# Kernel tuning notes

Measured on AMD Instinct MI355X. Metric: run time of the kernel, lower is better.

## Reference

```python
import math
import jax, jax.numpy as jnp
from jax import lax

D_MODEL = 1024
BATCH = 8
SEQ = 2048
DEPTH = 1
DEC_BATCH = 32
DEC_SEQ = 1
PAST_LEN = 16384
PAGE_SIZE = 128

PLE_DIM = 256
GDN_HEADS = 8
GDN_DK = 64
GDN_DV = 64
GDN_WIDTH = GDN_HEADS * GDN_DV
GDN_QK_DIM = GDN_HEADS * GDN_DK
CONV_WIDTH = 4
CONV_DIM = 2 * GDN_QK_DIM + GDN_WIDTH
GDN_CHUNK = 64
MLA_HEADS = 8
MLA_NOPE = 64
MLA_ROPE = 32
MLA_VDIM = 64
MLA_QK = MLA_NOPE + MLA_ROPE
MLA_WIDTH = MLA_HEADS * MLA_VDIM
Q_LORA = 384
KV_LORA = 256
ROPE_THETA = 10000.0
ATTN_SCALE = MLA_QK ** -0.5
Q_BLOCK = 128
MIX_WIDTH = GDN_WIDTH + MLA_WIDTH
D_FF = -(-8 * D_MODEL // (3 * 256)) * 256
IN_SPLITS = (CONV_DIM, CONV_DIM + GDN_HEADS, CONV_DIM + 2 * GDN_HEADS,
             CONV_DIM + 2 * GDN_HEADS + GDN_WIDTH,
             CONV_DIM + 2 * GDN_HEADS + GDN_WIDTH + Q_LORA)
IN_DIM = IN_SPLITS[-1] + KV_LORA + MLA_ROPE
EPS = 1e-6


def rmsnorm(x, g):
    xf = x.astype(jnp.float32)
    y = xf * lax.rsqrt(jnp.mean(xf * xf, axis=-1, keepdims=True) + EPS)
    return (y * g.astype(jnp.float32)).astype(x.dtype)


def l2norm(x):
    xf = x.astype(jnp.float32)
    return xf * lax.rsqrt(jnp.sum(xf * xf, axis=-1, keepdims=True) + EPS)


def rope_tables(pos):
    half = MLA_ROPE // 2
    inv_freq = ROPE_THETA ** (-jnp.arange(half, dtype=jnp.float32) / half)
    ang = pos.astype(jnp.float32)[:, None] * inv_freq[None, :]
    return jnp.cos(ang), jnp.sin(ang)


def apply_rope(x, cos, sin):
    extra = x.ndim - 3
    c = cos.reshape(cos.shape[:1] + (1,) * extra + cos.shape[1:])
    s = sin.reshape(sin.shape[:1] + (1,) * extra + sin.shape[1:])
    xf = x.astype(jnp.float32)
    half = MLA_ROPE // 2
    x1, x2 = xf[..., :half], xf[..., half:]
    return jnp.concatenate([x1 * c - x2 * s, x1 * s + x2 * c], axis=-1).astype(x.dtype)


def split_in(z):
    return jnp.split(z, list(IN_SPLITS), axis=-1)


def causal_conv(ext, w):
    s = ext.shape[1] - (CONV_WIDTH - 1)
    y = ext[:, 0:s] * w[0]
    for j in range(1, CONV_WIDTH):
        y = y + ext[:, j:j + s] * w[j]
    return jax.nn.silu(y)


def gdn_prep(conv_out, a, b, a_log, dt_bias):
    bsz, s, _ = conv_out.shape
    q = l2norm(conv_out[..., :GDN_QK_DIM].reshape(bsz, s, GDN_HEADS, GDN_DK)) * (GDN_DK ** -0.5)
    k = l2norm(conv_out[..., GDN_QK_DIM:2 * GDN_QK_DIM].reshape(bsz, s, GDN_HEADS, GDN_DK))
    v = conv_out[..., 2 * GDN_QK_DIM:].reshape(bsz, s, GDN_HEADS, GDN_DV).astype(jnp.float32)
    g = -jnp.exp(a_log.astype(jnp.float32)) * jax.nn.softplus(a.astype(jnp.float32) + dt_bias.astype(jnp.float32))
    beta = jax.nn.sigmoid(b.astype(jnp.float32))
    return q, k, v, g, beta


def gdn_chunked(q, k, v, g, beta):
    bsz, s, h, dk = k.shape
    dv = v.shape[-1]
    c = GDN_CHUNK
    n = s // c

    def to_chunks(t):
        return jnp.moveaxis(t.reshape((bsz, n, c, h) + t.shape[3:]), 3, 1)

    q, k, v, g, beta = [to_chunks(t) for t in (q, k, v, g, beta)]
    gc = jnp.cumsum(g, axis=-1)
    tril = jnp.tril(jnp.ones((c, c), bool))
    strict = jnp.tril(jnp.ones((c, c), bool), -1)
    decay = jnp.exp(jnp.where(tril, gc[..., :, None] - gc[..., None, :], -jnp.inf))
    kb = k * beta[..., None]
    vb = v * beta[..., None]
    a_mat = jnp.where(strict, jnp.einsum('bhncd,bhnsd->bhncs', kb, k) * decay, 0.0)
    eye = jnp.eye(c, dtype=jnp.float32)
    t_inv = lax.linalg.triangular_solve(a_mat + eye, jnp.broadcast_to(eye, a_mat.shape), left_side=True, lower=True)
    u = t_inv @ vb
    w = t_inv @ (kb * jnp.exp(gc)[..., None])
    qk = jnp.einsum('bhncd,bhnsd->bhncs', q, k) * decay
    xs = tuple(jnp.moveaxis(t, 2, 0) for t in (q, k, u, w, gc, qk))

    def step(state, inp):
        q_c, k_c, u_c, w_c, g_c, qk_c = inp
        v_new = u_c - jnp.einsum('bhcd,bhde->bhce', w_c, state)
        o = jnp.einsum('bhcd,bhde->bhce', q_c * jnp.exp(g_c)[..., None], state) + jnp.einsum('bhcs,bhse->bhce', qk_c, v_new)
        g_last = g_c[..., -1]
        state = state * jnp.exp(g_last)[..., None, None] + jnp.einsum(
            'bhcd,bhce->bhde', k_c * jnp.exp(g_last[..., None] - g_c)[..., None], v_new)
        return state, o

    s0 = jnp.zeros((bsz, h, dk, dv), jnp.float32)
    s_fin, o = lax.scan(step, s0, xs)
    o = jnp.moveaxis(o, 0, 2).reshape(bsz, h, s, dv).transpose(0, 2, 1, 3)
    return o, s_fin


def gdn_recurrent(q, k, v, g, beta, s0):
    xs = tuple(jnp.moveaxis(t, 1, 0) for t in (q, k, v, g, beta))

    def step(state, inp):
        q_t, k_t, v_t, g_t, b_t = inp
        state = state * jnp.exp(g_t)[..., None, None]
        delta = (v_t - jnp.einsum('bhd,bhde->bhe', k_t, state)) * b_t[..., None]
        state = state + jnp.einsum('bhd,bhe->bhde', k_t, delta)
        return state, jnp.einsum('bhd,bhde->bhe', q_t, state)

    s_fin, o = lax.scan(step, s0.astype(jnp.float32), xs)
    return jnp.moveaxis(o, 0, 1), s_fin


def gdn_output(o, z, g_out):
    bsz, s = o.shape[:2]
    gate = jax.nn.silu(z.astype(jnp.float32).reshape(bsz, s, GDN_HEADS, GDN_DV))
    return (rmsnorm(o, g_out) * gate).reshape(bsz, s, GDN_WIDTH)


def mla_project(qa, kva, cos, sin, g_q_a, w_q_b, g_q_nope, g_q_rope, g_kv_a, g_k_rope):
    bsz, s = qa.shape[:2]
    q = (rmsnorm(qa, g_q_a) @ w_q_b).reshape(bsz, s, MLA_HEADS, MLA_QK)
    q_nope = rmsnorm(q[..., :MLA_NOPE], g_q_nope)
    q_rope = apply_rope(rmsnorm(q[..., MLA_NOPE:], g_q_rope), cos, sin)
    c_kv = rmsnorm(kva[..., :KV_LORA], g_kv_a)
    k_rope = apply_rope(rmsnorm(kva[..., KV_LORA:], g_k_rope), cos, sin)
    return q_nope, q_rope, c_kv, k_rope


def mla_expand(c_kv, w_kv_b, g_k_nope):
    kv = (c_kv @ w_kv_b).reshape(c_kv.shape[:-1] + (MLA_HEADS, MLA_NOPE + MLA_VDIM))
    return rmsnorm(kv[..., :MLA_NOPE], g_k_nope), kv[..., MLA_NOPE:]


def mla_prompt_attention(q_nope, q_rope, k_nope, k_rope, v):
    bsz, s, h, _ = q_nope.shape
    nb = s // Q_BLOCK
    qn = jnp.moveaxis(q_nope.reshape(bsz, nb, Q_BLOCK, h, MLA_NOPE), 1, 0)
    qr = jnp.moveaxis(q_rope.reshape(bsz, nb, Q_BLOCK, h, MLA_ROPE), 1, 0)
    key_pos = jnp.arange(s)
    kn = k_nope.astype(jnp.float32)
    kr = k_rope.astype(jnp.float32)
    vf = v.astype(jnp.float32)

    def block(args):
        qn_b, qr_b, i = args
        sc = (jnp.einsum('bqhd,bkhd->bhqk', qn_b.astype(jnp.float32), kn)
              + jnp.einsum('bqhd,bkd->bhqk', qr_b.astype(jnp.float32), kr)) * ATTN_SCALE
        qpos = i * Q_BLOCK + jnp.arange(Q_BLOCK)
        sc = jnp.where(qpos[:, None] >= key_pos[None, :], sc, -jnp.inf)
        p = jax.nn.softmax(sc, axis=-1)
        return jnp.einsum('bhqk,bkhd->bqhd', p, vf)

    o = lax.map(block, (qn, qr, jnp.arange(nb)))
    return jnp.moveaxis(o, 0, 1).reshape(bsz, s, h * MLA_VDIM)


def mla_sample_attention(q_nope, q_rope, ckv_new, kr_new, ckv_pool, kr_pool, page_table, w_kv_b, g_k_nope):
    bsz, t, h, _ = q_nope.shape
    qn = q_nope.astype(jnp.float32)
    qr = q_rope.astype(jnp.float32)

    def scores(k_nope, k_rope):
        return (jnp.einsum('bqhd,bkhd->bhqk', qn, k_nope.astype(jnp.float32))
                + jnp.einsum('bqhd,bkd->bhqk', qr, k_rope.astype(jnp.float32))) * ATTN_SCALE

    kn, vv = mla_expand(ckv_new, w_kv_b, g_k_nope)
    causal = jnp.tril(jnp.ones((t, t), bool))
    sc = jnp.where(causal, scores(kn, kr_new), -jnp.inf)
    m = sc.max(axis=-1)
    p = jnp.exp(sc - m[..., None])
    l = p.sum(axis=-1)
    acc = jnp.einsum('bhqk,bkhd->bhqd', p, vv.astype(jnp.float32))

    def page_step(carry, pages):
        m, l, acc = carry
        kn_p, v_p = mla_expand(ckv_pool[pages], w_kv_b, g_k_nope)
        sc_p = scores(kn_p, kr_pool[pages])
        m_new = jnp.maximum(m, sc_p.max(axis=-1))
        alpha = jnp.exp(m - m_new)
        p_p = jnp.exp(sc_p - m_new[..., None])
        l = l * alpha + p_p.sum(axis=-1)
        acc = acc * alpha[..., None] + jnp.einsum('bhqk,bkhd->bhqd', p_p, v_p.astype(jnp.float32))
        return (m_new, l, acc), None

    (m, l, acc), _ = lax.scan(page_step, (m, l, acc), page_table.T)
    o = acc / l[..., None]
    return o.transpose(0, 2, 1, 3).reshape(bsz, t, h * MLA_VDIM)


def layer_tail(h, o_mix, p, w_o, g_ffn, w_ffn_gate, w_ffn_up, w_ffn_down, g_ple, w_ple_gate, w_ple_proj):
    h = h + o_mix.astype(h.dtype) @ w_o
    u = rmsnorm(h, g_ffn)
    h = h + (jax.nn.silu(u @ w_ffn_gate) * (u @ w_ffn_up)) @ w_ffn_down
    gate = jax.nn.sigmoid(rmsnorm(h, g_ple) @ w_ple_gate)
    return h + (p.astype(h.dtype) @ w_ple_proj) * gate


def setup_inputs(seed: int = 0) -> dict:
    key = jax.random.key(seed)
    k = jax.random.split(key, 32)

    def nrm(i, shape, scale):
        return jax.random.normal(k[i], shape, jnp.float32) * scale

    def gain(i, n):
        return 1.0 + 0.02 * jax.random.normal(k[i], (DEPTH, n), jnp.float32)

    n_pages = PAST_LEN // PAGE_SIZE
    n_used = DEC_BATCH * n_pages
    n_phys = n_used + (n_used + 3) // 4
    page_table = jax.random.permutation(k[6], n_phys)[:n_used].reshape(DEC_BATCH, n_pages).astype(jnp.int32)
    a_log = jnp.log(jax.random.uniform(k[12], (DEPTH, GDN_HEADS), jnp.float32, 1.0, 16.0))
    dt = jnp.exp(jax.random.uniform(k[13], (DEPTH, GDN_HEADS), jnp.float32, math.log(1e-3), math.log(1e-1)))
    dt_bias = dt + jnp.log(-jnp.expm1(-dt))
# ... rest of the reference not shown
```

## Files before the change

### kernel.hip

```cpp
#include <hip/hip_runtime.h>
#include <stdint.h>
#include <cstdio>
#include <hip/hip_cooperative_groups.h>
namespace cg = cooperative_groups;


__device__ __forceinline__ int otid();
#define PG8_TID() otid()
namespace pg8 {
#define PG8_LAS __attribute__((address_space(3)))
typedef unsigned short bf16_t;
typedef short bf16x8 __attribute__((ext_vector_type(8)));
typedef float f32x4 __attribute__((ext_vector_type(4)));
typedef unsigned u32x4 __attribute__((ext_vector_type(4)));
constexpr int BM = 256, BK = 64, HALF = 128, HTB = HALF * BK * 2  , STAGE_BYTES = 8 * HTB, NXCD = 8, WGM = 8;

__host__ __device__ __forceinline__ int lds_byte(int r, int c) { const int st = (r >> 4) * 2 + (c >> 5), rr = r & 15, cc = c & 31, ob = rr * 64 + cc * 2; return st * 1024 + (ob ^ (((ob >> 9) & 1) << 5)); }
__host__ __device__ __forceinline__ void stage_rc(int b, int& R, int& C) { const int st = b / 1024, sb = b % 1024, swz = sb ^ (((sb >> 9) & 1) << 5); R = (st >> 1) * 16 + swz / 64; C = (st & 1) * 32 + (swz % 64) / 2; }
__host__ __device__ __forceinline__ int perm32(int rho) { const int n = rho >> 4, i = rho & 15; return 8 * (i >> 2) + 4 * n + (i & 3); }

struct Unit { int pm, pn; };
struct Gemm { const bf16_t* A; const bf16_t* Bt; int M, N, K; };

struct StaticOrder {
// ... 1062 lines not shown
    __builtin_amdgcn_sched_barrier(0);
    {
        float U[64];
#pragma unroll
        for (int i = 0; i < 64; ++i) { U[i] = bf2f(vbase[i * 1536 + lane]) * BT[i]; }
#pragma unroll
        for (int i = 1; i < 64; ++i) {
            float su = 0.f;
#pragma unroll
            for (int j4 = 0; j4 < i; j4 += 4) {
                const float4 av = *(const float4*)(AT + i * 64 + j4);
                su += av.x * U[j4];
                if (j4 + 1 < i) su += av.y * U[j4 + 1];
                if (j4 + 2 < i) su += av.z * U[j4 + 2];
                if (j4 + 3 < i) su += av.w * U[j4 + 3];
            }
            U[i] -= su;
            __builtin_amdgcn_sched_barrier(0);
        }
        float* UTg = a.gUT() + ((size_t)u * 64 + lane) * 64;
#pragma unroll
        for (int i = 0; i < 64; i += 4) *(float4*)(UTg + 4 * ((i >> 2) ^ (lane & 15))) = (float4){U[i], U[i + 1], U[i + 2], U[i + 3]};
    }
    asm volatile("" ::: "memory");
    __builtin_amdgcn_sched_barrier(0);
    {
        float W[64];
#pragma unroll
        for (int i = 0; i < 64; ++i) { W[i] = bf2f(kbase[i * 1536 + lane]); }
        bf16_t* Kdg = a.gKd() + ((size_t)u * 64 + lane) * 64;
#pragma unroll
        for (int pc = 0; pc < 8; ++pc) {
            float t[8];
#pragma unroll
            for (int jj = 0; jj < 8; ++jj) { const int j = 32 * (pc >> 2) + 16 * (jj >> 2) + 4 * (pc & 3) + (jj & 3); t[jj] = W[j] * ED[j]; }
            u32x4 w; w.x = cvtpk(t[0], t[1]); w.y = cvtpk(t[2], t[3]); w.z = cvtpk(t[4], t[5]); w.w = cvtpk(t[6], t[7]);
            *(u32x4*)(Kdg + 8 * (pc ^ (lane & 7))) = w;
        }
#pragma unroll
        for (int i = 0; i < 64; ++i) W[i] *= BT[i] * EG[i];
#pragma unroll
        for (int i = 1; i < 64; ++i) {
            float sw = 0.f;
#pragma unroll
            for (int j4 = 0; j4 < i; j4 += 4) {
                const float4 av = *(const float4*)(AT + i * 64 + j4);
                sw += av.x * W[j4];
                if (j4 + 1 < i) sw += av.y * W[j4 + 1];
                if (j4 + 2 < i) sw += av.z * W[j4 + 2];
                if (j4 + 3 < i) sw += av.w * W[j4 + 3];
            }
            W[i] -= sw;
            __builtin_amdgcn_sched_barrier(0);
        }
        bf16_t* Wng = a.gWn() + (size_t)u * 4096; const int pp = pi_pos(lane);
#pragma unroll
        for (int i = 0; i < 64; ++i) Wng[i * 64 + (((pp >> 3) ^ (i & 7)) << 3) + (pp & 7)] = f2bf(-W[i]);
    }
    if (lane == 0) a.ggam()[u] = expf(gl);
}
__device__ __forceinline__ bf16x8 pack_acc2(const f32x4& x, const f32x4& y) {
    u32x4 w; w.x = cvtpk(x[0], x[1]); w.y = cvtpk(x[2], x[3]); w.z = cvtpk(y[0], y[1]); w.w = cvtpk(y[2], y[3]);
    return __builtin_bit_cast(bf16x8, w);
}
#define G2_SLOT 49152
__device__ __forceinline__ void g2_issue(const MK& a, size_t u, int n, LAS unsigned char* lds, int lw, int lane) {
    LAS unsigned char* dst = lds + (n % 3) * G2_SLOT;
    const char* srcs[4] = {(const char*)(a.gWn() + u * 4096), (const char*)(a.gQg() + u * 4096), (const char*)(a.gQK() + u * 4096), (const char*)(a.gKd() + u * 4096)};
#pragma unroll
    for (int m = 0; m < 4; ++m)
#pragma unroll
        for (int i = 0; i < 2; ++i) { const int piece = 2 * lw + i;
            __builtin_amdgcn_global_load_lds((const unsigned*)(srcs[m] + piece * 1024 + lane * 16), (LAS unsigned*)(dst + m * 8192 + piece * 1024), 16, 0, 0); }
    const char* us = (const char*)(a.gUT() + u * 4096);
#pragma unroll
    for (int i = 0; i < 4; ++i) { const int piece = 4 * lw + i;
        __builtin_amdgcn_global_load_lds((const unsigned*)(us + piece * 1024 + lane * 16), (LAS unsigned*)(dst + 32768 + piece * 1024), 16, 0, 0); }
}
__device__ __forceinline__ void gdn_scan_block(const MK& a, int bh, LAS unsigned char* lds) {
    const int tid = otid(), lane = tid & 63, wid = __builtin_amdgcn_readfirstlane(tid >> 6), i16 = lane & 15, q4 = lane >> 4;
    const int b = bh >> 3, h = bh & 7, sl = wid & 3;
    const bool loader = wid >= 4;
    f32x4 S[4];
#pragma unroll
    for (int mt = 0; mt < 4; ++mt) S[mt] = (f32x4){0.f, 0.f, 0.f, 0.f};
    __syncthreads();
    if (loader) { g2_issue(a, (size_t)bh * 32, 0, lds, wid - 4, lane); g2_issue(a, (size_t)bh * 32 + 1, 1, lds, wid - 4, lane); }
    for (int n = 0; n < 32; ++n) {
        if (loader) { if (n < 31) asm volatile("s_waitcnt vmcnt(12)" ::: "memory"); else asm volatile("s_waitcnt vmcnt(0)" ::: "memory"); }
        asm volatile("s_waitcnt lgkmcnt(0)" ::: "memory"); __builtin_amdgcn_s_barrier(); asm volatile("" ::: "memory");
        if (loader) { if (n + 2 < 32) g2_issue(a, (size_t)bh * 32 + n + 2, n + 2, lds, wid - 4, lane); }
        else {
            const LAS unsigned char* sb = lds + (n % 3) * G2_SLOT;
            const float gam = a.ggam()[(size_t)bh * 32 + n];
            bf16x8 Sb[2]; Sb[0] = pack_acc2(S[0], S[1]); Sb[1] = pack_acc2(S[2], S[3]);
            f32x4 Vn[4];
#pragma unroll
            for (int mt = 0; mt < 4; ++mt) Vn[mt] = *(const LAS f32x4*)(sb + 32768 + (16 * sl + i16) * 256 + 16 * ((4 * mt + q4) ^ i16));
#pragma unroll
            for (int mt = 0; mt < 4; ++mt)
#pragma unroll
                for (int ks = 0; ks < 2; ++ks) Vn[mt] = __builtin_amdgcn_mfma_f32_16x16x32_bf16(*(const LAS bf16x8*)(sb + (16 * mt + i16) * 128 + 16 * ((4 * ks + q4) ^ (i16 & 7))), Sb[ks], Vn[mt], 0, 0, 0);
            bf16x8 Vb[2]; Vb[0] = pack_acc2(Vn[0], Vn[1]); Vb[1] = pack_acc2(Vn[2], Vn[3]);
            f32x4 O[4];
#pragma unroll
            for (int mt = 0; mt < 4; ++mt) {
                O[mt] = (f32x4){0.f, 0.f, 0.f, 0.f};
#pragma unroll
                for (int ks = 0; ks < 2; ++ks) {
                    const int fo = (16 * mt + i16) * 128 + 16 * ((4 * ks + q4) ^ (i16 & 7));
                    O[mt] = __builtin_amdgcn_mfma_f32_16x16x32_bf16(*(const LAS bf16x8*)(sb + 8192 + fo), Sb[ks], O[mt], 0, 0, 0);
                    O[mt] = __builtin_amdgcn_mfma_f32_16x16x32_bf16(*(const LAS bf16x8*)(sb + 16384 + fo), Vb[ks], O[mt], 0, 0, 0);
                }
            }
#pragma unroll
            for (int mt = 0; mt < 4; ++mt) {
                S[mt] = S[mt] * gam;
#pragma unroll
                for (int ks = 0; ks < 2; ++ks) S[mt] = __builtin_amdgcn_mfma_f32_16x16x32_bf16(*(const LAS bf16x8*)(sb + 24576 + (16 * mt + i16) * 128 + 16 * ((4 * ks + q4) ^ (i16 & 7))), Vb[ks], S[mt], 0, 0, 0);
            }
            float* og = a.goraw() + ((size_t)b * SEQ + n * 64 + 4 * q4) * 512 + h * 64 + 16 * sl + i16;
#pragma unroll
            for (int mt = 0; mt < 4; ++mt)
#pragma unroll
                for (int r = 0; r < 4; ++r) og[(size_t)(16 * mt + r) * 512] = O[mt][r];
        }
    }
    if (!loader) {
        float* so = a.out + O_GSP + ((size_t)bh * 64 + 4 * q4) * 64 + 16 * sl + i16;
#pragma unroll
        for (int mt = 0; mt < 4; ++mt)
#pragma unroll
            for (int r = 0; r < 4; ++r) so[(size_t)(16 * mt + r) * 64] = S[mt][r];
    }
    __syncthreads();
}
__device__ __forceinline__ void gdn_out_token(const MK& a, int row, int lane) {
    const float* op = a.goraw() + (size_t)row * 512 + 8 * lane;
    const float4 x0 = *(const float4*)op, x1 = *(const float4*)(op + 4);
    float o[8] = {x0.x, x0.y, x0.z, x0.w, x1.x, x1.y, x1.z, x1.w}, zg[8];
    bf8_to_f32(*(const bf16x8*)(a.Z() + (size_t)row * ZW + OFF_Z + 8 * lane), zg);
    float ss = 0.f;
#pragma unroll
    for (int e = 0; e < 8; ++e) ss += o[e] * o[e];
    ss += __shfl_xor(ss, 1); ss += __shfl_xor(ss, 2); ss += __shfl_xor(ss, 4);
    const float rs = rsqrtf(ss * (1.f / 64.f) + EPSV);
    const float4 g0 = *(const float4*)(a.g_gdn_out + 8 * (lane & 7)), g1 = *(const float4*)(a.g_gdn_out + 8 * (lane & 7) + 4);
    const float gg_[8] = {g0.x, g0.y, g0.z, g0.w, g1.x, g1.y, g1.z, g1.w};
#pragma unroll
    for (int e = 0; e < 8; ++e) o[e] = o[e] * rs * gg_[e] * zg[e] * fast_sigmoid(zg[e]);
    *(bf16x8*)(a.omix() + (size_t)row * 1024 + 8 * lane) = f32_to_bf8(o);
}

#define SROW 1040
#define SSLOT (32 * SROW)
#define KR_OFF (4 * SSLOT)
#define WQ_OFF (KR_OFF + 4 * 4096)
#define QR_OFF (WQ_OFF + 2048)
#define PG_OFF (QR_OFF + 1024)
#define PT_OFF (PG_OFF + 64)
#define AL_OFF (PT_OFF + 1024)
#define SAMP_LDS_END (AL_OFF + 64)
__device__ __forceinline__ void samp_issue(const MK& a, int g, LAS unsigned char* lds, const int* PG, int wid, int lane) {
    const int phys = __builtin_amdgcn_readfirstlane(((const LAS int*)(lds + PG_OFF))[g >> 2]);
    const int tok0 = (g & 3) * 32 + 4 * wid, slot = g & 3;
    const float* cs = a.cache_ckv + ((size_t)phys * 128 + tok0) * 256 + lane * 4;
#pragma unroll
    for (int i = 0; i < 4; ++i) __builtin_amdgcn_global_load_lds((const unsigned*)(cs + i * 256), (LAS unsigned*)(lds + slot * SSLOT + (4 * wid + i) * SROW), 16, 0, 0);
    const float* ks = a.cache_krope + ((size_t)phys * 128 + tok0 + (lane >> 5)) * 32 + (lane & 31);
#pragma unroll
    for (int i = 0; i < 2; ++i) __builtin_amdgcn_global_load_lds((const unsigned*)(ks + i * 64), (LAS unsigned*)(lds + KR_OFF + slot * 4096 + (4 * wid + 2 * i) * 128), 4, 0, 0);
}
__device__ __forceinline__ void samp_attn_unit(const MK& a, int u, char* smem, LAS unsigned char* lds) {
    const int tid = otid(), lane = tid & 63, h = __builtin_amdgcn_readfirstlane(tid >> 6), i16 = lane & 15, q4 = lane >> 4;
    const int b = u >> 3, sp = u & 7;
    float* WQ = (float*)(smem + WQ_OFF);
    float* QR = (float*)(smem + QR_OFF);
    int* PG = (int*)(smem + PG_OFF);
    const float SCL = 0.14724445f;
    post_q_item(a, (NPT + b) * 8 + h, lane);
    __syncthreads();
    {
        const int h_ = tid >> 6, l_ = tid & 63, q4_ = l_ >> 4, idx = l_ & 15, d = 16 * (idx >> 2) + 4 * q4_ + (idx & 3);
        WQ[tid] = a.g_k_nope[d] * a.qh()[((size_t)(NPT + b) * 8 + h_) * 96 + d] * SCL;
        if (tid < 256) QR[tid] = a.qh()[((size_t)(NPT + b) * 8 + (tid >> 5)) * 96 + 64 + (tid & 31)] * SCL;
        if (tid < 16) PG[tid] = a.page_table[b * NPAGES + sp * 16 + tid];
    }
    bf16x8 wf[4][8];
#pragma unroll
    for (int mt = 0; mt < 4; ++mt)
#pragma unroll
        for (int ks = 0; ks < 8; ++ks) wf[mt][ks] = *(const bf16x8*)(a.WknT() + (size_t)(h * 64 + 16 * mt + i16) * 256 + 32 * ks + 8 * q4);
#pragma unroll
    for (int mt = 0; mt < 4; ++mt)
#pragma unroll
        for (int ks = 0; ks < 8; ++ks) asm volatile("" : "+v"(wf[mt][ks]));
    __syncthreads();
    samp_issue(a, 0, lds, PG, h, lane); samp_issue(a, 1, lds, PG, h, lane); samp_issue(a, 2, lds, PG, h, lane);
    const LAS float* QRl = (const LAS float*)(lds + QR_OFF) + h * 32 + 8 * q4;
    const LAS float* WQl = (const LAS float*)(lds + WQ_OFF) + (h * 4 + q4) * 16;
    float m = -INFINITY, lsum = 0.f;
    f32x4 latv[2]; latv[0] = (f32x4){0.f, 0.f, 0.f, 0.f}; latv[1] = (f32x4){0.f, 0.f, 0.f, 0.f};
    for (int g = 0; g < 64; ++g) {
        if (g <= 61) asm volatile("s_waitcnt vmcnt(12)" ::: "memory"); else if (g == 62) asm volatile("s_waitcnt vmcnt(6)" ::: "memory"); else asm volatile("s_waitcnt vmcnt(0)" ::: "memory");
        asm volatile("s_waitcnt lgkmcnt(0)" ::: "memory"); __builtin_amdgcn_s_barrier(); asm volatile("" ::: "memory");
        if (g + 3 < 64) samp_issue(a, g + 3, lds, PG, h, lane);
        const LAS float* Cs = (const LAS float*)(lds + (g & 3) * SSLOT); const LAS float* KR = (const LAS float*)(lds + KR_OFF + (g & 3) * 4096);
        float sc[2];
#pragma unroll
        for (int hf = 0; hf < 2; ++hf) {
            f32x4 acc[4];
#pragma unroll
            for (int mt = 0; mt < 4; ++mt) acc[mt] = (f32x4){0.f, 0.f, 0.f, 0.f};
            const LAS float* cp = Cs + (16 * hf + i16) * (SROW / 4) + 8 * q4;
#pragma unroll
            for (int ks = 0; ks < 8; ++ks) {
                const f32x4 f0 = *(const LAS f32x4*)(cp + 32 * ks), f1 = *(const LAS f32x4*)(cp + 32 * ks + 4);
                u32x4 w; w.x = cvtpk(f0[0], f0[1]); w.y = cvtpk(f0[2], f0[3]); w.z = cvtpk(f1[0], f1[1]); w.w = cvtpk(f1[2], f1[3]);
                const bf16x8 cf = __builtin_bit_cast(bf16x8, w);
#pragma unroll
                for (int mt = 0; mt < 4; ++mt) acc[mt] = __builtin_amdgcn_mfma_f32_16x16x32_bf16(wf[mt][ks], cf, acc[mt], 0, 0, 0);
            }
            float ss = 0.f, dot = 0.f, rd = 0.f;
#pragma unroll
            for (int mt = 0; mt < 4; ++mt) {
                const f32x4 wq = *(const LAS f32x4*)(WQl + 4 * mt);
                ss += acc[mt][0] * acc[mt][0] + acc[mt][1] * acc[mt][1] + acc[mt][2] * acc[mt][2] + acc[mt][3] * acc[mt][3];
                dot += acc[mt][0] * wq[0] + acc[mt][1] * wq[1] + acc[mt][2] * wq[2] + acc[mt][3] * wq[3];
            }
            {
                const LAS float* kp = KR + (16 * hf + i16) * 32 + 8 * q4;
                const f32x4 k0 = *(const LAS f32x4*)kp, k1 = *(const LAS f32x4*)(kp + 4), q0 = *(const LAS f32x4*)QRl, q1 = *(const LAS f32x4*)(QRl + 4);
                rd = k0[0] * q0[0] + k0[1] * q0[1] + k0[2] * q0[2] + k0[3] * q0[3] + k1[0] * q1[0] + k1[1] * q1[1] + k1[2] * q1[2] + k1[3] * q1[3];
            }
            ss += __shfl_xor(ss, 16); dot += __shfl_xor(dot, 16); rd += __shfl_xor(rd, 16);
            ss += __shfl_xor(ss, 32); dot += __shfl_xor(dot, 32); rd += __shfl_xor(rd, 32);
            sc[hf] = dot * rsqrtf(ss * (1.f / 64.f) + EPSV) + rd;
        }
        float gm = fmaxf(sc[0], sc[1]);
#pragma unroll
        for (int o = 1; o < 16; o <<= 1) gm = fmaxf(gm, __shfl_xor(gm, o));
        const float mn = fmaxf(m, gm);
        const float alpha = __builtin_amdgcn_exp2f(m - mn), p0 = __builtin_amdgcn_exp2f(sc[0] - mn), p1 = __builtin_amdgcn_exp2f(sc[1] - mn);
        m = mn;
        lsum = lsum * alpha + p0 + p1;
        if (q4 == 0) { ((LAS float*)(lds + PT_OFF))[h * 32 + i16] = p0; ((LAS float*)(lds + PT_OFF))[h * 32 + 16 + i16] = p1; if (i16 == 0) ((LAS float*)(lds + AL_OFF))[h] = alpha; }
        asm volatile("s_waitcnt lgkmcnt(0)" ::: "memory"); __builtin_amdgcn_s_barrier(); asm volatile("" ::: "memory");
        {
            u32x4 pw = {0u, 0u, 0u, 0u};
            if (i16 < 8) { const f32x4 pa = *(const LAS f32x4*)(lds + PT_OFF + (i16 * 32 + 8 * q4) * 4), pb_ = *(const LAS f32x4*)(lds + PT_OFF + (i16 * 32 + 8 * q4 + 4) * 4);
                pw.x = cvtpk(pa[0], pa[1]); pw.y = cvtpk(pa[2], pa[3]); pw.z = cvtpk(pb_[0], pb_[1]); pw.w = cvtpk(pb_[2], pb_[3]); }
            const bf16x8 pfr = __builtin_bit_cast(bf16x8, pw);
            const f32x4 al = *(const LAS f32x4*)(lds + AL_OFF + (q4 & 1) * 16);
#pragma unroll
            for (int nt = 0; nt < 2; ++nt) {
                const LAS float* cc = Cs + (8 * q4) * (SROW / 4) + 32 * h + 16 * nt + i16;
                u32x4 cw; cw.x = cvtpk(cc[0], cc[SROW / 4]); cw.y = cvtpk(cc[2 * (SROW / 4)], cc[3 * (SROW / 4)]); cw.z = cvtpk(cc[4 * (SROW / 4)], cc[5 * (SROW / 4)]); cw.w = cvtpk(cc[6 * (SROW / 4)], cc[7 * (SROW / 4)]);
                latv[nt] = latv[nt] * al;
                latv[nt] = __builtin_amdgcn_mfma_f32_16x16x32_bf16(pfr, __builtin_bit_cast(bf16x8, cw), latv[nt], 0, 0, 0);
            }
        }
    }
#pragma unroll
    for (int o = 1; o < 16; o <<= 1) lsum += __shfl_xor(lsum, o);
    if (lane == 0) { float* o = a.part() + ((size_t)u * 8 + h) * 260; o[0] = m * 0.69314718f; o[1] = lsum; }
    if (q4 < 2) {
#pragma unroll
        for (int nt = 0; nt < 2; ++nt)
#pragma unroll
            for (int r = 0; r < 4; ++r) a.part()[((size_t)u * 8 + 4 * q4 + r) * 260 + 4 + 32 * h + 16 * nt + i16] = latv[nt][r];
    }
}
__device__ __forceinline__ void samp_comb_unit(const MK& a, int u, char* smem) {
    float* slat = (float*)smem;
    const int b = u >> 3, h = u & 7, tid = otid() & 255;
    const size_t row = NPT + b;
    const float* q = a.qh() + (row * 8 + h) * 96;
    float s_self = 0.f;
    for (int d = 0; d < 64; ++d) s_self += q[d] * a.kh()[(row * 8 + h) * 64 + d];
    for (int d = 0; d < 32; ++d) s_self += q[64 + d] * a.krf()[row * 32 + d];
    s_self *= 0.10206207261596577f;
    float m = s_self;
    for (int s = 0; s < 8; ++s) m = fmaxf(m, a.part()[((size_t)(b * 8 + s) * 8 + h) * 260]);
    const float pself = expf(s_self - m);
    float l = pself, lat = 0.f;
    for (int s = 0; s < 8; ++s) {
        const float* p = a.part() + ((size_t)(b * 8 + s) * 8 + h) * 260;
        const float w = expf(p[0] - m);
        l += p[1] * w; lat += p[4 + tid] * w;
    }
    __syncthreads();
    slat[tid] = lat;
    __syncthreads();
    if (tid < 64) {
        float o = 0.f;
        for (int c = 0; c < 256; ++c) o += slat[c] * a.w_kv_b[(size_t)c * 1024 + h * 128 + 64 + tid];
        o += pself * a.KV()[row * 1024 + h * 128 + 64 + tid];
        a.omix()[row * 1024 + 512 + h * 64 + tid] = f2bf(o / l);
    }
}

#define XB_TMO      128
#define XB_XCNT(j)  (256  + 64 * (j))
#define XB_XSUB(j)  (1280 + 64 * (j))
#define XB_XGEN(j)  (2304 + 64 * (j))
#define XB_TOP      3328
#define XB_TOPGEN   3392
#define XCD_BAR_WORDS 3456
#define XB_SPIN_CAP (1u << 18)

__device__ __forceinline__ unsigned xb_ld(unsigned* p)              { return __hip_atomic_load(p, __ATOMIC_RELAXED, __HIP_MEMORY_SCOPE_AGENT); }
__device__ __forceinline__ unsigned xb_add(unsigned* p, unsigned v) { return __hip_atomic_fetch_add(p, v, __ATOMIC_RELAXED, __HIP_MEMORY_SCOPE_AGENT); }
__device__ __forceinline__ unsigned xb_xcc_id() { return (unsigned)__builtin_amdgcn_s_getreg((3 << 11) | 20) & 0xFu; }
#define XB_SPIN(cond, bar) do { unsigned _sp = 0; while (cond) { __builtin_amdgcn_s_sleep(1); \
    if ((++_sp & 255u) == 0u) { if (xb_ld(&(bar)[XB_TMO])) break; if (_sp > XB_SPIN_CAP) { atomicAdd(&(bar)[XB_TMO], 1u); break; } } } } while (0)

struct XcdBarrier {
    unsigned* bar; unsigned x;
    volatile LAS unsigned* st;
};

__device__ __forceinline__ XcdBarrier xcd_barrier_post(unsigned* bar, volatile LAS unsigned* st) {
    XcdBarrier b; b.bar = bar; b.x = xb_xcc_id(); b.st = st;
    if (threadIdx.x == 0) (void)xb_add(&bar[XB_XCNT(b.x)], 1u);
    return b;
}
__device__ __forceinline__ void xcd_barrier_complete(unsigned* bar, unsigned x, unsigned& nloc, unsigned& nx) {
    const unsigned G = gridDim.x * gridDim.y * gridDim.z;
    unsigned sum, cnt, mine, sp = 0u;
    for (;;) {
        sum = 0u; cnt = 0u; mine = 0u;
#pragma unroll
        for (unsigned j = 0; j < 16; ++j) { const unsigned c = xb_ld(&bar[XB_XCNT(j)]); sum += c; cnt += (c > 0u) ? 1u : 0u; mine = (j == x) ? c : mine; }
        if (sum == G) break;
        __builtin_amdgcn_s_sleep(1);
        if ((++sp & 255u) == 0u) { if (xb_ld(&bar[XB_TMO])) break; if (sp > XB_SPIN_CAP) { atomicAdd(&bar[XB_TMO], 1u); break; } }
    }
    nloc = mine > 0u ? mine : 1u; nx = cnt > 0u ? cnt : 1u;
}

__device__ __forceinline__ void xcd_barrier(const XcdBarrier& b) {
    asm volatile("s_waitcnt vmcnt(0)" ::: "memory");
    __syncthreads();
    if (threadIdx.x == 0) {
        unsigned* bar = b.bar;
        __builtin_amdgcn_s_waitcnt(0);
        unsigned nloc = b.st[0], nx = b.st[1];
        if (nloc == 0u) { xcd_barrier_complete(bar, b.x, nloc, nx); b.st[0] = nloc; b.st[1] = nx; }
        const unsigned old = xb_add(&bar[XB_XSUB(b.x)], 1u);
        const unsigned gen = old / nloc;
        if (old + 1u == (gen + 1u) * nloc) {
            __builtin_amdgcn_fence(__ATOMIC_RELEASE, "agent");
            asm volatile("s_waitcnt vmcnt(0)" ::: "memory");
            const unsigned og = xb_add(&bar[XB_TOP], 1u);
            const unsigned tg = og / nx;
            if (og + 1u == (tg + 1u) * nx) xb_add(&bar[XB_TOPGEN], 1u);
            else XB_SPIN(xb_ld(&bar[XB_TOPGEN]) == tg, bar);
            __builtin_amdgcn_fence(__ATOMIC_ACQUIRE, "agent");
            xb_add(&bar[XB_XGEN(b.x)], 1u);
            asm volatile("s_waitcnt vmcnt(0)" ::: "memory");
        } else {
            XB_SPIN(xb_ld(&bar[XB_XGEN(b.x)]) == gen, bar);
            __builtin_amdgcn_fence(__ATOMIC_ACQUIRE, "agent");
            asm volatile("s_waitcnt vmcnt(0)" ::: "memory");
        }
    }
    __syncthreads();
}

#define XB_ST_OFF 155648
#define LDS_BYTES 155904
static_assert(SAMP_LDS_END <= LDS_BYTES, "LDS map");
#define GSYNC() do { xcd_barrier(xbar); } while (0)
__global__ __launch_bounds__(NTHR, 2) void mega(MK a) {
    cg::grid_group grid = cg::this_grid();
    char* smem = (char*)lds_raw;
    LAS unsigned char* lds = (LAS unsigned char*)lds_raw;
    otid_init();
    if (threadIdx.x < 2) ((LAS unsigned*)(lds_raw + XB_ST_OFF))[threadIdx.x] = 0u;
    __syncthreads();
    const XcdBarrier xbar = xcd_barrier_post(a.ctl(), (volatile LAS unsigned*)(LAS void*)(lds_raw + XB_ST_OFF));
    const int bid = blockIdx.x, nb = gridDim.x, ngw = nb * NWAVE;
#define LOCAL_IDS const int tid = otid(), lane = tid & 63, wid = tid >> 6, half = tid >> 8, gw = bid * NWAVE + wid; (void)lane; (void)half; (void)gw; (void)wid;

    {
    LOCAL_IDS
    {
        const int T0 = 88 * 16, T1 = 24 * 6, T2 = 32 * 4, T3 = 16 * 4, T4 = 32 * 16, T5 = 176 * 16, T7 = 32 * 44, T8 = 32 * 16, T9 = 32 * 4;
        const int TT = T0 + T1 + T2 + T3 + T4 + T5 + T7 + T8 + T9;
        float* scr = (float*)(smem + wid * 8704);
        for (int it = gw; it < TT; it += ngw) {
            int r = it;
            if (r < T0) { const int nt_ = r % 88, kb = r / 88, nv = 2736 - 32 * nt_; wt_item(a.w_in, 2736, 32 * nt_, nv < 0 ? 0 : (nv > 32 ? 32 : nv), a.WinT(), 1024, 32 * nt_, 64 * kb, scr, lane); continue; } r -= T0;
            if (r < T1) { const int nt_ = r % 24, kb = r / 24; wt_item(a.w_q_b, 768, 32 * nt_, 32, a.WqbT(), 384, 32 * nt_, 64 * kb, scr, lane); continue; } r -= T1;
            if (r < T2) { const int nt_ = r % 32, kb = r / 32; wt_item(a.w_kv_b, 1024, 32 * nt_, 32, a.WkvT(), 256, 32 * nt_, 64 * kb, scr, lane); continue; } r -= T2;
            if (r < T3) { const int nt_ = r % 16, kb = r / 16, h = nt_ >> 1; wt_item(a.w_kv_b, 1024, h * 128 + 32 * (nt_ & 1), 32, a.WknT(), 256, 32 * nt_, 64 * kb, scr, lane); continue; } r -= T3;
            if (r < T4) { const int nt_ = r % 32, kb = r / 32; wt_item(a.w_o, 1024, 32 * nt_, 32, a.WoT(), 1024, 32 * nt_, 64 * kb, scr, lane); continue; } r -= T4;
            if (r < T5) { const int nt_ = r % 176, kb = r / 176, pn = nt_ >> 3, wi = nt_ & 7;
                wt_item(wi < 4 ? a.w_gate : a.w_up, DFF, pn * 128 + (wi & 3) * 32, 32, a.WguT(), 1024, 32 * nt_, 64 * kb, scr, lane); continue; } r -= T5;
            if (r < T7) { const int nt_ = r % 32, kb = r / 32; wt_item(a.w_down, 1024, 32 * nt_, 32, a.WdT(), DFF, 32 * nt_, 64 * kb, scr, lane); continue; } r -= T7;
            if (r < T8) { const int nt_ = r % 32, kb = r / 32; wt_item(a.w_ple_gate, 1024, 32 * nt_, 32, a.WpgT(), 1024, 32 * nt_, 64 * kb, scr, lane); continue; } r -= T8;
            { const int nt_ = r % 32, kb = r / 32; wt_item(a.w_ple_proj, 1024, 32 * nt_, 32, a.WppT(), 256, 32 * nt_, 64 * kb, scr, lane); }
        }
        for (int e = (bid * NTHR + tid); e < 2049 * 16; e += nb * NTHR) {
            const int pos = e >> 4, i = e & 15; const float ang = (pos == 2048 ? (float)PAST : (float)pos) * powf(10000.f, -(float)i / 16.f);
            a.ropecs()[pos * 32 + i] = cosf(ang); a.ropecs()[pos * 32 + 16 + i] = sinf(ang);
        }
        for (int row = gw; row < MPAD; row += ngw) {
            const float* src = row < NPT ? a.x_prompt + (size_t)row * 1024 : a.x_sample + (size_t)(row < NTOK ? row - NPT : 0) * 1024;
            rms1024_row(src, a.g_attn, a.xn() + (size_t)row * 1024, row >= NTOK, lane);
            ushort4 w = {0, 0, 0, 0};
            if (row < NTOK) { const float* ps = row < NPT ? a.p_prompt + (size_t)row * 256 : a.p_sample + (size_t)(row - NPT) * 256; const float4 v = *(const float4*)(ps + lane * 4); w.x = f2bf(v.x); w.y = f2bf(v.y); w.z = f2bf(v.z); w.w = f2bf(v.w); }
            *(ushort4*)(a.pb() + (size_t)row * 256 + lane * 4) = w;
            if (row >= NTOK) { for (int j = 0; j < 4; ++j) { ushort4 z = {0, 0, 0, 0}; *(ushort4*)(a.omix() + (size_t)row * 1024 + lane * 4 + 256 * j) = z; } }
// ... 117 lines not shown
```

Measured before the change: 1.194 ms.

## Convert paged MLA latent cache tiles to bf16 once in LDS for decode attention

The sample-decode MLA attention now streams fp32 latent cache tiles into a 3-slot raw buffer. One cooperative pass per tile converts each into a double-buffered, padded bf16 tile. The score MFMA loop and the PV MFMA (via transposed LDS reads) consume that bf16 tile, so each element is no longer converted from fp32 twice. The score loop also interleaves both 16-token halves with software-prefetched fragments, and the rope-key loads use 16-byte copies on four waves. This adds an extra LDS pass and reworked wait counts, which risks synchronisation errors.

After: 1.171 ms. 2.0% less time.

```diff
diff --git a/kernel.hip b/kernel.hip
--- a/kernel.hip
+++ b/kernel.hip
@@ -1238,25 +1238,35 @@
     *(bf16x8*)(a.omix() + (size_t)row * 1024 + 8 * lane) = f32_to_bf8(o);
 }
 
-#define SROW 1040
-#define SSLOT (32 * SROW)
-#define KR_OFF (4 * SSLOT)
+#define SSLOT 32768
+#define TL_OFF (3 * SSLOT)
+#define CST 264
+#define KR_OFF (TL_OFF + 2 * 32 * CST * 2)
 #define WQ_OFF (KR_OFF + 4 * 4096)
 #define QR_OFF (WQ_OFF + 2048)
 #define PG_OFF (QR_OFF + 1024)
 #define PT_OFF (PG_OFF + 64)
 #define AL_OFF (PT_OFF + 1024)
 #define SAMP_LDS_END (AL_OFF + 64)
-__device__ __forceinline__ void samp_issue(const MK& a, int g, LAS unsigned char* lds, const int* PG, int wid, int lane) {
+__device__ __forceinline__ void samp_issue(const MK& a, int g, LAS unsigned char* lds, int wid, int lane) {
     const int phys = __builtin_amdgcn_readfirstlane(((const LAS int*)(lds + PG_OFF))[g >> 2]);
-    const int tok0 = (g & 3) * 32 + 4 * wid, slot = g & 3;
+    const int tok0 = (g & 3) * 32 + 4 * wid;
     const float* cs = a.cache_ckv + ((size_t)phys * 128 + tok0) * 256 + lane * 4;
 #pragma unroll
-    for (int i = 0; i < 4; ++i) __builtin_amdgcn_global_load_lds((const unsigned*)(cs + i * 256), (LAS unsigned*)(lds + slot * SSLOT + (4 * wid + i) * SROW), 16, 0, 0);
-    const float* ks = a.cache_krope + ((size_t)phys * 128 + tok0 + (lane >> 5)) * 32 + (lane & 31);
-#pragma unroll
-    for (int i = 0; i < 2; ++i) __builtin_amdgcn_global_load_lds((const unsigned*)(ks + i * 64), (LAS unsigned*)(lds + KR_OFF + slot * 4096 + (4 * wid + 2 * i) * 128), 4, 0, 0);
-}
+    for (int i = 0; i < 4; ++i) __builtin_amdgcn_global_load_lds((const unsigned*)(cs + i * 256), (LAS unsigned*)(lds + (g % 3) * SSLOT + (4 * wid + i) * 1024), 16, 0, 0);
+    if (wid < 4) __builtin_amdgcn_global_load_lds((const unsigned*)(a.cache_krope + ((size_t)phys * 128 + (g & 3) * 32 + 8 * wid) * 32 + lane * 4), (LAS unsigned*)(lds + KR_OFF + (g & 3) * 4096 + wid * 1024), 16, 0, 0);
+}
+__device__ __forceinline__ void samp_convert(int g, LAS unsigned char* lds, int tid) {
+    const int st = tid >> 4, c16 = (tid & 15) * 16;
+    const LAS float* src = (const LAS float*)(lds + (g % 3) * SSLOT) + st * 256 + c16;
+    const f32x4 x0 = *(const LAS f32x4*)src, x1 = *(const LAS f32x4*)(src + 4), x2 = *(const LAS f32x4*)(src + 8), x3 = *(const LAS f32x4*)(src + 12);
+    u32x4 w0, w1; w0.x = cvtpk(x0[0], x0[1]); w0.y = cvtpk(x0[2], x0[3]); w0.z = cvtpk(x1[0], x1[1]); w0.w = cvtpk(x1[2], x1[3]);
+    w1.x = cvtpk(x2[0], x2[1]); w1.y = cvtpk(x2[2], x2[3]); w1.z = cvtpk(x3[0], x3[1]); w1.w = cvtpk(x3[2], x3[3]);
+    LAS bf16_t* dst = (LAS bf16_t*)(lds + TL_OFF + (g & 1) * 32 * CST * 2) + st * CST + c16;
+    *(LAS u32x4*)dst = w0; *(LAS u32x4*)(dst + 8) = w1;
+}
+#define SAMP_WAITV(n5, n4) do { if (h < 4) asm volatile("s_waitcnt vmcnt(" #n5 ")" ::: "memory"); else asm volatile("s_waitcnt vmcnt(" #n4 ")" ::: "memory"); } while (0)
+#define SAMP_BAR() do { asm volatile("s_waitcnt lgkmcnt(0)" ::: "memory"); __builtin_amdgcn_s_barrier(); asm volatile("" ::: "memory"); } while (0)
 __device__ __forceinline__ void samp_attn_unit(const MK& a, int u, char* smem, LAS unsigned char* lds) {
     const int tid = otid(), lane = tid & 63, h = __builtin_amdgcn_readfirstlane(tid >> 6), i16 = lane & 15, q4 = lane >> 4;
     const int b = u >> 3, sp = u & 7;
@@ -1282,46 +1292,53 @@
 #pragma unroll
         for (int ks = 0; ks < 8; ++ks) asm volatile("" : "+v"(wf[mt][ks]));
     __syncthreads();
-    samp_issue(a, 0, lds, PG, h, lane); samp_issue(a, 1, lds, PG, h, lane); samp_issue(a, 2, lds, PG, h, lane);
+    samp_issue(a, 0, lds, h, lane); samp_issue(a, 1, lds, h, lane); samp_issue(a, 2, lds, h, lane);
+    SAMP_WAITV(10, 8);
+    SAMP_BAR();
+    samp_convert(0, lds, tid);
     const LAS float* QRl = (const LAS float*)(lds + QR_OFF) + h * 32 + 8 * q4;
     const LAS float* WQl = (const LAS float*)(lds + WQ_OFF) + (h * 4 + q4) * 16;
     float m = -INFINITY, lsum = 0.f;
     f32x4 latv[2]; latv[0] = (f32x4){0.f, 0.f, 0.f, 0.f}; latv[1] = (f32x4){0.f, 0.f, 0.f, 0.f};
     for (int g = 0; g < 64; ++g) {
-        if (g <= 61) asm volatile("s_waitcnt vmcnt(12)" ::: "memory"); else if (g == 62) asm volatile("s_waitcnt vmcnt(6)" ::: "memory"); else asm volatile("s_waitcnt vmcnt(0)" ::: "memory");
-        asm volatile("s_waitcnt lgkmcnt(0)" ::: "memory"); __builtin_amdgcn_s_barrier(); asm volatile("" ::: "memory");
-        if (g + 3 < 64) samp_issue(a, g + 3, lds, PG, h, lane);
-        const LAS float* Cs = (const LAS float*)(lds + (g & 3) * SSLOT); const LAS float* KR = (const LAS float*)(lds + KR_OFF + (g & 3) * 4096);
+        SAMP_BAR();
+        if (g + 3 < 64) samp_issue(a, g + 3, lds, h, lane);
+        const LAS bf16_t* Tl = (const LAS bf16_t*)(lds + TL_OFF + (g & 1) * 32 * CST * 2); const LAS float* KR = (const LAS float*)(lds + KR_OFF + (g & 3) * 4096);
         float sc[2];
-#pragma unroll
-        for (int hf = 0; hf < 2; ++hf) {
-            f32x4 acc[4];
-#pragma unroll
-            for (int mt = 0; mt < 4; ++mt) acc[mt] = (f32x4){0.f, 0.f, 0.f, 0.f};
-            const LAS float* cp = Cs + (16 * hf + i16) * (SROW / 4) + 8 * q4;
+        {
+            f32x4 acc[2][4];
+#pragma unroll
+            for (int hf = 0; hf < 2; ++hf)
+#pragma unroll
+                for (int mt = 0; mt < 4; ++mt) acc[hf][mt] = (f32x4){0.f, 0.f, 0.f, 0.f};
+            const LAS bf16_t* cp0 = Tl + i16 * CST + 8 * q4; const LAS bf16_t* cp1 = cp0 + 16 * CST;
+            bf16x8 c0 = *(const LAS bf16x8*)cp0, c1 = *(const LAS bf16x8*)cp1;
 #pragma unroll
             for (int ks = 0; ks < 8; ++ks) {
-                const f32x4 f0 = *(const LAS f32x4*)(cp + 32 * ks), f1 = *(const LAS f32x4*)(cp + 32 * ks + 4);
-                u32x4 w; w.x = cvtpk(f0[0], f0[1]); w.y = cvtpk(f0[2], f0[3]); w.z = cvtpk(f1[0], f1[1]); w.w = cvtpk(f1[2], f1[3]);
-                const bf16x8 cf = __builtin_bit_cast(bf16x8, w);
-#pragma unroll
-                for (int mt = 0; mt < 4; ++mt) acc[mt] = __builtin_amdgcn_mfma_f32_16x16x32_bf16(wf[mt][ks], cf, acc[mt], 0, 0, 0);
+                bf16x8 n0 = c0, n1 = c1;
+                if (ks < 7) { n0 = *(const LAS bf16x8*)(cp0 + 32 * (ks + 1)); n1 = *(const LAS bf16x8*)(cp1 + 32 * (ks + 1)); }
+#pragma unroll
+                for (int mt = 0; mt < 4; ++mt) { acc[0][mt] = __builtin_amdgcn_mfma_f32_16x16x32_bf16(wf[mt][ks], c0, acc[0][mt], 0, 0, 0); acc[1][mt] = __builtin_amdgcn_mfma_f32_16x16x32_bf16(wf[mt][ks], c1, acc[1][mt], 0, 0, 0); }
+                c0 = n0; c1 = n1;
             }
-            float ss = 0.f, dot = 0.f, rd = 0.f;
-#pragma unroll
-            for (int mt = 0; mt < 4; ++mt) {
-                const f32x4 wq = *(const LAS f32x4*)(WQl + 4 * mt);
-                ss += acc[mt][0] * acc[mt][0] + acc[mt][1] * acc[mt][1] + acc[mt][2] * acc[mt][2] + acc[mt][3] * acc[mt][3];
-                dot += acc[mt][0] * wq[0] + acc[mt][1] * wq[1] + acc[mt][2] * wq[2] + acc[mt][3] * wq[3];
+#pragma unroll
+            for (int hf = 0; hf < 2; ++hf) {
+                float ss = 0.f, dot = 0.f, rd = 0.f;
+#pragma unroll
+                for (int mt = 0; mt < 4; ++mt) {
+                    const f32x4 wq = *(const LAS f32x4*)(WQl + 4 * mt);
+                    ss += acc[hf][mt][0] * acc[hf][mt][0] + acc[hf][mt][1] * acc[hf][mt][1] + acc[hf][mt][2] * acc[hf][mt][2] + acc[hf][mt][3] * acc[hf][mt][3];
+                    dot += acc[hf][mt][0] * wq[0] + acc[hf][mt][1] * wq[1] + acc[hf][mt][2] * wq[2] + acc[hf][mt][3] * wq[3];
+                }
+                {
+                    const LAS float* kp = KR + (16 * hf + i16) * 32 + 8 * q4;
+                    const f32x4 k0 = *(const LAS f32x4*)kp, k1 = *(const LAS f32x4*)(kp + 4), q0 = *(const LAS f32x4*)QRl, q1 = *(const LAS f32x4*)(QRl + 4);
+                    rd = k0[0] * q0[0] + k0[1] * q0[1] + k0[2] * q0[2] + k0[3] * q0[3] + k1[0] * q1[0] + k1[1] * q1[1] + k1[2] * q1[2] + k1[3] * q1[3];
+                }
+                ss += __shfl_xor(ss, 16); dot += __shfl_xor(dot, 16); rd += __shfl_xor(rd, 16);
+                ss += __shfl_xor(ss, 32); dot += __shfl_xor(dot, 32); rd += __shfl_xor(rd, 32);
+                sc[hf] = dot * rsqrtf(ss * (1.f / 64.f) + EPSV) + rd;
             }
-            {
-                const LAS float* kp = KR + (16 * hf + i16) * 32 + 8 * q4;
-                const f32x4 k0 = *(const LAS f32x4*)kp, k1 = *(const LAS f32x4*)(kp + 4), q0 = *(const LAS f32x4*)QRl, q1 = *(const LAS f32x4*)(QRl + 4);
-                rd = k0[0] * q0[0] + k0[1] * q0[1] + k0[2] * q0[2] + k0[3] * q0[3] + k1[0] * q1[0] + k1[1] * q1[1] + k1[2] * q1[2] + k1[3] * q1[3];
-            }
-            ss += __shfl_xor(ss, 16); dot += __shfl_xor(dot, 16); rd += __shfl_xor(rd, 16);
-            ss += __shfl_xor(ss, 32); dot += __shfl_xor(dot, 32); rd += __shfl_xor(rd, 32);
-            sc[hf] = dot * rsqrtf(ss * (1.f / 64.f) + EPSV) + rd;
         }
         float gm = fmaxf(sc[0], sc[1]);
 #pragma unroll
@@ -1331,21 +1348,24 @@
         m = mn;
         lsum = lsum * alpha + p0 + p1;
         if (q4 == 0) { ((LAS float*)(lds + PT_OFF))[h * 32 + i16] = p0; ((LAS float*)(lds + PT_OFF))[h * 32 + 16 + i16] = p1; if (i16 == 0) ((LAS float*)(lds + AL_OFF))[h] = alpha; }
-        asm volatile("s_waitcnt lgkmcnt(0)" ::: "memory"); __builtin_amdgcn_s_barrier(); asm volatile("" ::: "memory");
+        if (g <= 60) SAMP_WAITV(10, 8); else if (g == 61) SAMP_WAITV(5, 4); else SAMP_WAITV(0, 0);
+        SAMP_BAR();
         {
             u32x4 pw = {0u, 0u, 0u, 0u};
             if (i16 < 8) { const f32x4 pa = *(const LAS f32x4*)(lds + PT_OFF + (i16 * 32 + 8 * q4) * 4), pb_ = *(const LAS f32x4*)(lds + PT_OFF + (i16 * 32 + 8 * q4 + 4) * 4);
                 pw.x = cvtpk(pa[0], pa[1]); pw.y = cvtpk(pa[2], pa[3]); pw.z = cvtpk(pb_[0], pb_[1]); pw.w = cvtpk(pb_[2], pb_[3]); }
             const bf16x8 pfr = __builtin_bit_cast(bf16x8, pw);
             const f32x4 al = *(const LAS f32x4*)(lds + AL_OFF + (q4 & 1) * 16);
+            const bf16_t* tb0 = (const bf16_t*)(smem + TL_OFF + (g & 1) * 32 * CST * 2) + (8 * q4 + (i16 >> 2)) * CST + 32 * h + 4 * (i16 & 3);
 #pragma unroll
             for (int nt = 0; nt < 2; ++nt) {
-                const LAS float* cc = Cs + (8 * q4) * (SROW / 4) + 32 * h + 16 * nt + i16;
-                u32x4 cw; cw.x = cvtpk(cc[0], cc[SROW / 4]); cw.y = cvtpk(cc[2 * (SROW / 4)], cc[3 * (SROW / 4)]); cw.z = cvtpk(cc[4 * (SROW / 4)], cc[5 * (SROW / 4)]); cw.w = cvtpk(cc[6 * (SROW / 4)], cc[7 * (SROW / 4)]);
+                const s16x4 c0 = tr_read(tb0 + 16 * nt), c1 = tr_read(tb0 + 16 * nt + 4 * CST);
+                const bf16x8 cfr = __builtin_shufflevector(c0, c1, 0, 1, 2, 3, 4, 5, 6, 7);
                 latv[nt] = latv[nt] * al;
-                latv[nt] = __builtin_amdgcn_mfma_f32_16x16x32_bf16(pfr, __builtin_bit_cast(bf16x8, cw), latv[nt], 0, 0, 0);
+                latv[nt] = __builtin_amdgcn_mfma_f32_16x16x32_bf16(pfr, cfr, latv[nt], 0, 0, 0);
             }
         }
+        if (g + 1 < 64) samp_convert(g + 1, lds, tid);
     }
 #pragma unroll
     for (int o = 1; o < 16; o <<= 1) lsum += __shfl_xor(lsum, o);
```
